# Performance work log

Measured on AMD Instinct MI355X. Metric: run time of the kernel, lower is better.

## Reference

```python
import functools
import jax, jax.numpy as jnp
from jax import lax

D_MODEL = 1024
BATCH = 32
SEQ = 256
DEPTH = 1
DEC_BATCH = 8
DEC_SEQ = 1024
PAST_LEN = 256

GRID_W = 64
N_HEADS = 8
N_KV_HEADS = 2
HEAD_DIM = 64
GROUP = N_HEADS // N_KV_HEADS
ATTN_W = N_HEADS * HEAD_DIM
KV_W = N_KV_HEADS * HEAD_DIM
WINDOW = 128
ATTN_SCALE = HEAD_DIM ** -0.5
ROPE_BASE = 10000.0
ROPE_PAIRS_AXIS = HEAD_DIM // 4
D_RNN = 512
N_RNN_BLOCKS = 8
RNN_BLOCK = D_RNN // N_RNN_BLOCKS
CONV_W = 4
CONV_LEFT = 2
RG_C = 8.0
D_MIX = ATTN_W + D_RNN
D_IN = ATTN_W + 2 * KV_W + 2 * D_RNN
N_MOD = 6
PEER_HEADS = 8
N_KEYS = 128
N_EXPERTS = N_KEYS * N_KEYS
PEER_DQ = 256
PEER_TOPK = 16
PEER_BLOCK = 128
EPS = 1e-6


def rms_norm(x, g):
    xf = x.astype(jnp.float32)
    y = xf * lax.rsqrt(jnp.mean(xf * xf, axis=-1, keepdims=True) + EPS)
    return (y * g.astype(jnp.float32)).astype(x.dtype)


def modulated_norm(x, g, shift, scale):
    return rms_norm(x, g) * (1 + scale) + shift


def adaln_mods(cvec, w_mod, b_mod):
    m = jnp.einsum('...d,de->...e', jax.nn.silu(cvec), w_mod) + b_mod
    return jnp.split(m, N_MOD, axis=-1)


def centred_dwconv(x, conv_w, conv_b):
    S = x.shape[1]
    xp = jnp.pad(x, ((0, 0), (CONV_LEFT, CONV_W - 1 - CONV_LEFT), (0, 0)))
    y = conv_b
    for j in range(CONV_W):
        y = y + xp[:, j:j + S] * conv_w[j]
    return y


def mixer_inputs(h, w_in, conv_w, conv_b):
    B, S = h.shape[:2]
    p = jnp.einsum('bsd,dp->bsp', h, w_in)
    q, k, v, xr, yg = jnp.split(p, [ATTN_W, ATTN_W + KV_W, ATTN_W + 2 * KV_W, ATTN_W + 2 * KV_W + D_RNN], axis=-1)
    q = q.reshape(B, S, N_HEADS, HEAD_DIM)
    k = k.reshape(B, S, N_KV_HEADS, HEAD_DIM)
    v = v.reshape(B, S, N_KV_HEADS, HEAD_DIM)
    xr = centred_dwconv(xr, conv_w, conv_b)
    return q, k, v, xr, yg


def block_diag(x, w):
    xb = x.reshape(x.shape[:-1] + (N_RNN_BLOCKS, RNN_BLOCK))
    return jnp.einsum('bsnc,ncd->bsnd', xb, w).reshape(x.shape)


def _lin_combine(left, right):
    a1, b1 = left
    a2, b2 = right
    return (a1 * a2, a2 * b1 + b2)


def rglru_direction(xr, w_a, b_a, w_i, b_i, lam, h0, reverse):
    xf = xr.astype(jnp.float32)
    r = jax.nn.sigmoid(block_diag(xf, w_a) + b_a)
    gi = jax.nn.sigmoid(block_diag(xf, w_i) + b_i)
    log_a = -RG_C * r * jax.nn.softplus(-lam.astype(jnp.float32))
    a = jnp.exp(log_a)
    b = jnp.sqrt(-jnp.expm1(2.0 * log_a)) * gi * xf
    a_cum, b_cum = lax.associative_scan(_lin_combine, (a, b), reverse=reverse, axis=1)
    return a_cum * h0[:, None, :].astype(jnp.float32) + b_cum


def rglru_mixer(xr, yg, rg_w_a, rg_b_a, rg_w_i, rg_b_i, rg_lambda, h0_f, h0_b):
    hf = rglru_direction(xr, rg_w_a[0], rg_b_a[0], rg_w_i[0], rg_b_i[0], rg_lambda[0], h0_f, False)
    hb = rglru_direction(xr, rg_w_a[1], rg_b_a[1], rg_w_i[1], rg_b_i[1], rg_lambda[1], h0_b, True)
    o = ((hf + hb) * jax.nn.gelu(yg.astype(jnp.float32))).astype(xr.dtype)
    return o, hf[:, -1], hb[:, 0]


def axial_rope(rows):
    row = jnp.repeat(jnp.arange(rows, dtype=jnp.float32), GRID_W)
    col = jnp.tile(jnp.arange(GRID_W, dtype=jnp.float32), rows)
    inv = ROPE_BASE ** (-jnp.arange(ROPE_PAIRS_AXIS, dtype=jnp.float32) / ROPE_PAIRS_AXIS)
    ang = jnp.concatenate([row[:, None] * inv, col[:, None] * inv], axis=-1)
    return jnp.cos(ang), jnp.sin(ang)


def apply_rope(x, cos, sin):
    xf = x.astype(jnp.float32)
    c = cos[None, :, None, :]
    s = sin[None, :, None, :]
    x1, x2 = xf[..., :HEAD_DIM // 2], xf[..., HEAD_DIM // 2:]
    return jnp.concatenate([x1 * c - x2 * s, x2 * c + x1 * s], axis=-1).astype(x.dtype)


def context_attention(q, k, v, sink):
    B, S = q.shape[:2]
    qg = q.reshape(B, S, N_KV_HEADS, GROUP, HEAD_DIM)
    s = jnp.einsum('bqkgd,bckd->bkgqc', qg, k).astype(jnp.float32) * ATTN_SCALE
    sk = jnp.broadcast_to(sink.astype(jnp.float32).reshape(1, N_KV_HEADS, GROUP, 1, 1), s.shape[:-1] + (1,))
    p = jax.nn.softmax(jnp.concatenate([s, sk], axis=-1), axis=-1)[..., :-1]
    o = jnp.einsum('bkgqc,bckd->bqkgd', p.astype(v.dtype), v)
    return o.reshape(B, S, ATTN_W)


def band_blocks(t, nb):
    B = t.shape[0]
    tp = jnp.pad(t, ((0, 0), (WINDOW, WINDOW), (0, 0), (0, 0))).reshape(B, nb + 2, WINDOW, N_KV_HEADS, HEAD_DIM)
    return jnp.concatenate([tp[:, :-2], tp[:, 1:-1], tp[:, 2:]], axis=2)


def latent_attention(q, k, v, sink, *, cos, sin, k_ctx, v_ctx):
    B, S = q.shape[:2]
    nb = S // WINDOW
    q = apply_rope(q, cos, sin)
    k = apply_rope(k, cos, sin)
    qb = q.reshape(B, nb, WINDOW, N_KV_HEADS, GROUP, HEAD_DIM)
    k_band = band_blocks(k, nb)
    v_band = band_blocks(v, nb)
    s_band = jnp.einsum('bnqkgd,bnckd->bkgnqc', qb, k_band).astype(jnp.float32) * ATTN_SCALE
    s_ctx = jnp.einsum('bnqkgd,bckd->bkgnqc', qb, k_ctx).astype(jnp.float32) * ATTN_SCALE
    blk = jnp.arange(nb)[:, None, None]
    qpos = blk * WINDOW + jnp.arange(WINDOW)[None, :, None]
    kpos = (blk - 1) * WINDOW + jnp.arange(3 * WINDOW)[None, None, :]
    mask = (jnp.abs(qpos - kpos) <= WINDOW) & (kpos >= 0) & (kpos < S)
    s_band = jnp.where(mask, s_band, -jnp.inf)
    sk = jnp.broadcast_to(sink.astype(jnp.float32).reshape(1, N_KV_HEADS, GROUP, 1, 1, 1), s_ctx.shape[:-1] + (1,))
    p = jax.nn.softmax(jnp.concatenate([s_band, s_ctx, sk], axis=-1), axis=-1)
    n_band = 3 * WINDOW
    n_ctx = k_ctx.shape[1]
    p_band = p[..., :n_band].astype(v.dtype)
    p_ctx = p[..., n_band:n_band + n_ctx].astype(v.dtype)
    o = (jnp.einsum('bkgnqc,bnckd->bnqkgd', p_band, v_band)
         + jnp.einsum('bkgnqc,bckd->bnqkgd', p_ctx, v_ctx))
    return o.reshape(B, S, ATTN_W)


def peer(h, w_query, sub_keys, u_tab, v_tab):
    B, S, D = h.shape
    xt = h.reshape((B * S) // PEER_BLOCK, PEER_BLOCK, D)

    def retrieve(xb):
        q = jnp.einsum('td,dhq->thq', xb, w_query)
        q1, q2 = jnp.split(q, 2, axis=-1)
        s1 = jnp.einsum('thq,hkq->thk', q1, sub_keys[:, 0]).astype(jnp.float32)
        s2 = jnp.einsum('thq,hkq->thk', q2, sub_keys[:, 1]).astype(jnp.float32)
        v1, i1 = lax.top_k(s1, PEER_TOPK)
        v2, i2 = lax.top_k(s2, PEER_TOPK)
        cand = (v1[..., :, None] + v2[..., None, :]).reshape(PEER_BLOCK, PEER_HEADS, PEER_TOPK * PEER_TOPK)
        cid = (i1[..., :, None] * N_KEYS + i2[..., None, :]).reshape(PEER_BLOCK, PEER_HEADS, PEER_TOPK * PEER_TOPK)
        best, pos = lax.top_k(cand, PEER_TOPK)
        eid = jnp.take_along_axis(cid, pos, axis=-1)
        g = jax.nn.softmax(best, axis=-1)
        u = jnp.take(u_tab, eid, axis=0)
        act = jax.nn.gelu(jnp.einsum('td,thkd->thk', xb, u).astype(jnp.float32))
        vv = jnp.take(v_tab, eid, axis=0)
        return jnp.einsum('thk,thkd->td', (g * act).astype(vv.dtype), vv)

    return lax.map(retrieve, xt).reshape(B, S, D)


def trunk_layer(x, mods, lw, attend, h0_f, h0_b):
    (g_mix, g_ffn, w_in, conv_w, conv_b, rg_w_a, rg_b_a, rg_w_i, rg_b_i, rg_lambda,
     attn_sink, w_out, pq, psk, pu, pv) = lw
    sh1, sc1, ga1, sh2, sc2, ga2 = mods
    h = modulated_norm(x, g_mix, sh1, sc1)
    q, k, v, xr, yg = mixer_inputs(h, w_in, conv_w, conv_b)
    o_att = attend(q, k, v, attn_sink)
    o_rnn, hf, hb = rglru_mixer(xr, yg, rg_w_a, rg_b_a, rg_w_i, rg_b_i, rg_lambda, h0_f, h0_b)
    mix = jnp.concatenate([o_att, o_rnn.astype(o_att.dtype)], axis=-1)
    x = x + ga1 * jnp.einsum('bsm,md->bsd', mix, w_out)
    h2 = modulated_norm(x, g_ffn, sh2, sc2)
    x = x + ga2 * peer(h2, pq, psk, pu, pv)
    return x, k, v, hf, hb


def setup_inputs(seed: int = 0) -> dict:
    key = jax.random.key(seed)
    ks = jax.random.split(key, 32)
    f32 = jnp.float32
    nrm = lambda k, shape, s: jax.random.normal(k, shape, f32) * s
    a0 = jax.random.uniform(ks[13], (DEPTH, 2, D_RNN), f32, 0.9, 0.999)
    sig = a0 ** (1.0 / RG_C)
    rg_lambda = jnp.log(sig) - jnp.log1p(-sig)
    return {
        "x_prompt": nrm(ks[0], (BATCH, SEQ, D_MODEL), 1.0),
        "x_sample": nrm(ks[1], (DEC_BATCH, DEC_SEQ, D_MODEL), 1.0),
        "cache_k": nrm(ks[2], (DEC_BATCH, DEPTH, PAST_LEN, N_KV_HEADS, HEAD_DIM), 1.0),
        "cache_v": nrm(ks[3], (DEC_BATCH, DEPTH, PAST_LEN, N_KV_HEADS, HEAD_DIM), 1.0),
        "state_rnn": nrm(ks[4], (DEC_BATCH, DEPTH, 2, D_RNN), 0.5),
        "c": nrm(ks[5], (DEC_BATCH, D_MODEL), 1.0),
        "c_ctx": nrm(ks[6], (D_MODEL,), 1.0),
        "w_mod": nrm(ks[7], (DEPTH, D_MODEL, N_MOD * D_MODEL), 0.5 * D_MODEL ** -0.5),
        "b_mod": nrm(ks[8], (DEPTH, N_MOD * D_MODEL), 0.02),
        "g_norm_mix": 1.0 + nrm(ks[9], (DEPTH, D_MODEL), 0.1),
        "g_norm_ffn": 1.0 + nrm(ks[10], (DEPTH, D_MODEL), 0.1),
        "w_in": nrm(ks[11], (DEPTH, D_MODEL, D_IN), D_MODEL ** -0.5),
        "conv_w": nrm(ks[12], (DEPTH, CONV_W, D_RNN), CONV_W ** -0.5),
        "conv_b": nrm(ks[14], (DEPTH, D_RNN), 0.02),
        "rg_w_a": nrm(ks[15], (DEPTH, 2, N_RNN_BLOCKS, RNN_BLOCK, RNN_BLOCK), RNN_BLOCK ** -0.5),
        "rg_b_a": nrm(ks[16], (DEPTH, 2, D_RNN), 0.02),
        "rg_w_i": nrm(ks[17], (DEPTH, 2, N_RNN_BLOCKS, RNN_BLOCK, RNN_BLOCK), RNN_BLOCK ** -0.5),
        "rg_b_i": nrm(ks[18], (DEPTH, 2, D_RNN), 0.02),
        "rg_lambda": rg_lambda,
        "attn_sink": nrm(ks[19], (DEPTH, N_HEADS), 0.5),
        "w_out": nrm(ks[20], (DEPTH, D_MIX, D_MODEL), D_MIX ** -0.5),
        "peer_w_query": nrm(ks[21], (DEPTH, D_MODEL, PEER_HEADS, PEER_DQ), D_MODEL ** -0.5),
        "peer_sub_keys": nrm(ks[22], (DEPTH, PEER_HEADS, 2, N_KEYS, PEER_DQ // 2), (PEER_DQ // 2) ** -0.5),
        "peer_u": nrm(ks[23], (DEPTH, N_EXPERTS, D_MODEL), D_MODEL ** -0.5),
        "peer_v": nrm(ks[24], (DEPTH, N_EXPERTS, D_MODEL), PEER_HEADS ** -0.5),
        "g_final": 1.0 + nrm(ks[25], (D_MODEL,), 0.1),
    }


def reference(x_prompt, x_sample, cache_k, cache_v, state_rnn, c, c_ctx, w_mod, b_mod,
              g_norm_mix, g_norm_ffn, w_in, conv_w, conv_b, rg_w_a, rg_b_a, rg_w_i, rg_b_i,
              rg_lambda, attn_sink, w_out, peer_w_query, peer_sub_keys, peer_u, peer_v, g_final):
    n_lat = x_sample.shape[1]
# ... rest of the reference not shown
```

## Files before the change

### kernel.hip

```cpp
#include <hip/hip_runtime.h>
#include <cstdio>
#include <cstdint>

#ifndef MK_DUP
#define MK_DUP -1
#endif
#ifndef MK_DRY_SKIP
#define MK_DRY_SKIP 0
#endif
#ifndef MK_N_LAUNCHES
#define MK_N_LAUNCHES 1
#endif

namespace pg8 {
#define PG8_LAS __attribute__((address_space(3)))
typedef unsigned short bf16_t;
typedef short bf16x8 __attribute__((ext_vector_type(8)));
typedef float f32x4 __attribute__((ext_vector_type(4)));
typedef unsigned u32x4 __attribute__((ext_vector_type(4)));
typedef unsigned u32x2 __attribute__((ext_vector_type(2)));
constexpr int BM = 256, BK = 64, HALF = 128, HTB = HALF * BK * 2, STAGE_BYTES = 8 * HTB, NXCD = 8, WGM = 8;

__host__ __device__ __forceinline__ int lds_byte(int r, int c) { const int st = (r >> 4) * 2 + (c >> 5), rr = r & 15, cc = c & 31, ob = rr * 64 + cc * 2; return st * 1024 + (ob ^ (((ob >> 9) & 1) << 5)); }
__host__ __device__ __forceinline__ void stage_rc(int b, int& R, int& C) { const int st = b / 1024, sb = b % 1024, swz = sb ^ (((sb >> 9) & 1) << 5); R = (st >> 1) * 16 + swz / 64; C = (st & 1) * 32 + (swz % 64) / 2; }
// ... 793 lines not shown
                f32x4 y0 = b0, y1 = b1;
#pragma unroll
                for (int tap = 0; tap < 4; ++tap) { const v4u x = xin[i + tap];
                    y0[0] += wt0[tap][0] * bflo(x.x); y0[1] += wt0[tap][1] * bfhi(x.x); y0[2] += wt0[tap][2] * bflo(x.y); y0[3] += wt0[tap][3] * bfhi(x.y);
                    y1[0] += wt1[tap][0] * bflo(x.z); y1[1] += wt1[tap][1] * bfhi(x.z); y1[2] += wt1[tap][2] * bflo(x.w); y1[3] += wt1[tap][3] * bfhi(x.w); }
                const int tk = 4 * tg + i;
                *(f32x4*)(XC32 + tk * 64 + 8 * c8) = y0; *(f32x4*)(XC32 + tk * 64 + 8 * c8 + 4) = y1;
                v4u w; w.x = pk2(y0[0], y0[1]); w.y = pk2(y0[2], y0[3]); w.z = pk2(y1[0], y1[1]); w.w = pk2(y1[2], y1[3]);
                *(v4u*)(XCB + tk * 128 + ((c8 ^ (tk & 7)) * 16)) = w; }
        }
        if (k + 1 < nchunk) RL_XLOAD((REV ? nchunk - 2 - k : k + 1) * 128);
        __syncthreads();
        if (k > 0 && last_tile && hi == 0) { CARRY[r32] = newcarry[0]; CARRY[32 + r32] = newcarry[1]; }
        const int tkA = 32 * w4 + r32;
#pragma unroll
        for (int chh = 0; chh < 2; ++chh) {
            const int che = chh * 32 + r32;
            float av[16], bv[16], Apre[4], Bpre[4];
            {
                f32x16 ga, gi;
#pragma unroll
                for (int r = 0; r < 16; ++r) { ga[r] = 0.f; gi[r] = 0.f; }
#pragma unroll
                for (int ks = 0; ks < 4; ++ks) {
                    const bf16x8 af = *(const bf16x8*)(XCB + tkA * 128 + (((2 * ks + hi) ^ (tkA & 7)) * 16));
                    const bf16x8 wa = *(const bf16x8*)(WG + che * 128 + (((2 * ks + hi) ^ (che & 7)) * 16));
                    const bf16x8 wi = *(const bf16x8*)(WG + 8192 + che * 128 + (((2 * ks + hi) ^ (che & 7)) * 16));
                    ga = __builtin_amdgcn_mfma_f32_32x32x16_bf16(af, wa, ga, 0, 0, 0);
                    gi = __builtin_amdgcn_mfma_f32_32x32x16_bf16(af, wi, gi, 0, 0, 0);
                }
#pragma unroll
                for (int r = 0; r < 16; ++r) { const int tk2 = 32 * w4 + crow(r, hi); const float x = XC32[tk2 * 64 + che];
                    const float rg = __builtin_amdgcn_rcpf(1.f + __builtin_amdgcn_exp2f(ga[r] + ba[chh])), ig = __builtin_amdgcn_rcpf(1.f + __builtin_amdgcn_exp2f(gi[r] + bi[chh])), a = __builtin_amdgcn_exp2f(rg * sp8[chh]);
                    av[r] = a; bv[r] = __builtin_amdgcn_sqrtf(fmaxf(1.f - a * a, 0.f)) * ig * x;
                    if ((r & 3) == 3) __builtin_amdgcn_sched_barrier(0); }
                float At, Bt;
                scan_prep<REV>(av, bv, hi, Apre, Bpre, At, Bt);
                if (hi == 0) { f32x2 ab; ab.x = At; ab.y = Bt; AGG[chh * 512 + w4 * 64 + che] = ab; }
            }
            __syncthreads();
            {
                float hin = CARRY[che];
                if (!REV) { for (int t2 = 0; t2 < w4; ++t2) { const f32x2 ab = AGG[chh * 512 + t2 * 64 + che]; hin = ab.x * hin + ab.y; } }
                else { for (int t2 = 3; t2 > w4; --t2) { const f32x2 ab = AGG[chh * 512 + t2 * 64 + che]; hin = ab.x * hin + ab.y; } }
                scan_finish<REV>(av, bv, Apre, Bpre, hin, HX + (size_t)(c0 + 32 * w4) * 512 + che, hi);
                if (last_tile) { const f32x2 ab = AGG[chh * 512 + w4 * 64 + che]; newcarry[chh] = ab.x * hin + ab.y; }
            }
        }
    }
#undef RL_XLOAD
    if (!lat && last_tile && hi == 0) { float* o = F.out + O_NEWRNN + (size_t)(seq * 2 + dirh) * 512 + n * 64; o[r32] = newcarry[0]; o[32 + r32] = newcarry[1]; }
}

__device__ __forceinline__ void rnn_unit(Frame& F, bool lat, int seq, int n) {
    const int tid = F.tid;
    const int S = lat ? SEQ_L : SEQ_C, tokbase = lat ? NCTX + seq * SEQ_L : seq * SEQ_C;
    __syncthreads();
    { float* CW = (float*)(F.lds + RL_CW); float* CARRY = (float*)(F.lds + RL_CARRY);
      if (tid < 320) CW[tid] = tid < 256 ? F.in[I_CONVW][(tid >> 6) * 512 + n * 64 + (tid & 63)] : F.in[I_CONVB][n * 64 + (tid - 256)];
      if (tid < 128) CARRY[tid] = lat ? F.in[I_SRNN][(size_t)(seq * 2 + (tid >> 6)) * 512 + n * 64 + (tid & 63)] : 0.f;
      const bf16* rgw = (const bf16*)(F.ws + WS_RGW);
#pragma unroll
      for (int i = 0; i < 4; ++i) { const int q = tid + 512 * i, ch = q & 7, d = (q >> 3) & 63, gate = (q >> 9) & 1, dir = q >> 10;
          const v4u w = *(const v4u*)(rgw + (size_t)((dir * 8 + n) * 2 + gate) * 4096 + d * 64 + ch * 8);
          *(v4u*)(F.lds + RL_WG + dir * 16384 + gate * 8192 + d * 128 + ((ch ^ (d & 7)) * 16)) = w; } }
    __syncthreads();
    if (F.wave < 4) rnn_dir<false>(F, lat, seq, n); else rnn_dir<true>(F, lat, seq, n);
    __syncthreads();
    { const int c4 = tid & 15, tk = tid >> 4;
      const float* HF = (const float*)(F.ws + WS_HF) + (size_t)tokbase * 512 + n * 64 + 4 * c4;
      const float* HB = (const float*)(F.ws + WS_H) + (size_t)tokbase * 512 + n * 64 + 4 * c4;
      const bf16* YG = (const bf16*)(F.ws + WS_YG) + (size_t)tokbase * 512 + n * 64 + 4 * c4;
      bf16* MIX = (bf16*)(F.ws + WS_MIX) + (size_t)tokbase * DM + 512 + n * 64 + 4 * c4;
      for (int t0 = tk; t0 < S; t0 += 32) {
          const f32x4 a = *(const f32x4*)(HF + (size_t)t0 * 512), b = *(const f32x4*)(HB + (size_t)t0 * 512); const v2u y = *(const v2u*)(YG + (size_t)t0 * 512);
          v2u o; o.x = pk2((a[0] + b[0]) * gelu_fast(bflo(y.x)), (a[1] + b[1]) * gelu_fast(bfhi(y.x))); o.y = pk2((a[2] + b[2]) * gelu_fast(bflo(y.y)), (a[3] + b[3]) * gelu_fast(bfhi(y.y)));
          *(v2u*)(MIX + (size_t)t0 * DM) = o; } }
    __syncthreads();
}

#ifndef MK_P3_TYPES
#define MK_P3_TYPES 15
#endif
__device__ __forceinline__ void p3_phase(Frame& F, int types = 15) {
    const int v = F.vcu;
#pragma unroll 1
    for (int i = 0; i < 832; ++i) {
        int type, idx;
        if (F.G == 256) {
            if (v < 64) { if (i > 0) break; type = 0; idx = v; }
            else { if (i >= 6) break; const int j = v - 64, sl = i >> 1, rep = i & 1; type = 1 + sl;
                const bool extra = sl == 0 ? (j < 64) : (sl == 1 ? (j >= 64 && j < 128) : (j >= 128));
                if (rep && !extra) continue; idx = rep ? 192 + (j - 64 * sl) : j; }
        } else { const int it = v + i * F.G; if (it >= 832) break;
            if (it < 64) { type = 0; idx = it; } else if (it < 320) { type = 1; idx = it - 64; } else if (it < 576) { type = 2; idx = it - 320; } else { type = 3; idx = it - 576; } }
        if (!((types >> type) & 1)) continue;
        const bool lat = type < 2;
        Frame L = F; asm volatile("" : "+v"(L.tid)); L.lane = L.tid & 63;
        asm volatile("" : "+s"(L.ws), "+s"(L.out));
        if ((type & 1) == 0) rnn_unit(L, lat, idx >> 3, idx & 7);
        else { if (lat) attn_unit(L, true, idx >> 5, (idx >> 4) & 1, idx & 15); else attn_unit(L, false, idx >> 3, (idx >> 2) & 1, idx & 3); }
    }
}

__device__ __forceinline__ unsigned key16(unsigned b, unsigned idx) { const unsigned s = (b & 0x8000u) ? (~b & 0xffffu) : (b | 0x8000u); return (s << 16) | idx; }
__device__ __forceinline__ float keyval16(unsigned k) { const unsigned s = k >> 16; const unsigned b = (s & 0x8000u) ? (s & 0x7fffu) : (~s & 0xffffu); return bf2f(b); }
__device__ __forceinline__ unsigned sortable32(float f) { const unsigned u = __builtin_bit_cast(unsigned, f); return (u & 0x80000000u) ? ~u : (u | 0x80000000u); }
template <int CTRL> __device__ __forceinline__ unsigned dppu(unsigned v) { return (unsigned)__builtin_amdgcn_update_dpp(0, (int)v, CTRL, 0xf, 0xf, true); }
template <int CTRL> __device__ __forceinline__ float dppf(float v) { return __builtin_bit_cast(float, __builtin_amdgcn_update_dpp(0, __builtin_bit_cast(int, v), CTRL, 0xf, 0xf, true)); }
__device__ __forceinline__ unsigned umax_(unsigned a, unsigned b) { return a > b ? a : b; }
__device__ __forceinline__ unsigned umin_(unsigned a, unsigned b) { return a < b ? a : b; }
__device__ __forceinline__ unsigned rowmax16u(unsigned x) { x = umax_(x, dppu<0xB1>(x)); x = umax_(x, dppu<0x4E>(x)); x = umax_(x, dppu<0x141>(x)); x = umax_(x, dppu<0x140>(x)); return x; }
__device__ __forceinline__ float rowmax16f(float x) { x = fmaxf(x, dppf<0xB1>(x)); x = fmaxf(x, dppf<0x4E>(x)); x = fmaxf(x, dppf<0x141>(x)); x = fmaxf(x, dppf<0x140>(x)); return x; }
__device__ __forceinline__ float rowsum16f(float x) { x += dppf<0xB1>(x); x += dppf<0x4E>(x); x += dppf<0x141>(x); x += dppf<0x140>(x); return x; }
__device__ __forceinline__ int rowsum16i(int x) { x += (int)dppu<0xB1>((unsigned)x); x += (int)dppu<0x4E>((unsigned)x); x += (int)dppu<0x141>((unsigned)x); x += (int)dppu<0x140>((unsigned)x); return x; }
#define CEX(a, b) do { const unsigned _h = umax_(a, b), _l = umin_(a, b); a = _h; b = _l; } while (0)

#ifndef P7_NCH
#define P7_NCH 8
#endif
constexpr int P7_CSH = (P7_NCH == 4 ? 12 : (P7_NCH == 8 ? 11 : (P7_NCH == 16 ? 10 : 9)));
constexpr int P7_WL = 16384;
constexpr int P7_TL = 0, P7_TE = 1024, P7_TG = 3072, P7_LE = 5120, P7_LG = 7168, P7_LSU = 9216, P7_LQ = 11264, P7_H2Q = 12160, P7_HST = 16256;
static_assert(P7_LQ + 512 <= P7_H2Q && (P7_H2Q % 16) == 0 && P7_HST + 16 <= P7_WL && P7_WL * 8 <= RING_BYTES, "P7 LDS map");

__device__ __forceinline__ float tkval(unsigned k) { return __builtin_bit_cast(float, k & 0xffff0000u); }
#define TKX(a, b) do { unsigned hi_, lo_; asm("v_max_f32 %0, %1, %2" : "=v"(hi_) : "v"(a), "v"(b)); asm("v_min_f32 %0, %1, %2" : "=v"(lo_) : "v"(a), "v"(b)); a = hi_; b = lo_; } while (0)
#define TK_SORT16(c) do { TKX(c[0], c[1]); TKX(c[2], c[3]); TKX(c[0], c[2]); TKX(c[1], c[3]); TKX(c[1], c[2]); TKX(c[4], c[5]); TKX(c[6], c[7]); TKX(c[4], c[6]); TKX(c[5], c[7]); TKX(c[5], c[6]); TKX(c[0], c[4]); TKX(c[2], c[6]); TKX(c[2], c[4]); TKX(c[1], c[5]); TKX(c[3], c[7]); TKX(c[3], c[5]); TKX(c[1], c[2]); TKX(c[3], c[4]); TKX(c[5], c[6]); TKX(c[8], c[9]); TKX(c[10], c[11]); TKX(c[8], c[10]); TKX(c[9], c[11]); TKX(c[9], c[10]); TKX(c[12], c[13]); TKX(c[14], c[15]); TKX(c[12], c[14]); TKX(c[13], c[15]); TKX(c[13], c[14]); TKX(c[8], c[12]); TKX(c[10], c[14]); TKX(c[10], c[12]); TKX(c[9], c[13]); TKX(c[11], c[15]); TKX(c[11], c[13]); TKX(c[9], c[10]); TKX(c[11], c[12]); TKX(c[13], c[14]); TKX(c[0], c[8]); TKX(c[4], c[12]); TKX(c[4], c[8]); TKX(c[2], c[10]); TKX(c[6], c[14]); TKX(c[6], c[10]); TKX(c[2], c[4]); TKX(c[6], c[8]); TKX(c[10], c[12]); TKX(c[1], c[9]); TKX(c[5], c[13]); TKX(c[5], c[9]); TKX(c[3], c[11]); TKX(c[7], c[15]); TKX(c[7], c[11]); TKX(c[3], c[5]); TKX(c[7], c[9]); TKX(c[11], c[13]); TKX(c[1], c[2]); TKX(c[3], c[4]); TKX(c[5], c[6]); TKX(c[7], c[8]); TKX(c[9], c[10]); TKX(c[11], c[12]); TKX(c[13], c[14]); } while (0)
#define TK_BITONIC16(c) do { TKX(c[0], c[8]); TKX(c[1], c[9]); TKX(c[2], c[10]); TKX(c[3], c[11]); TKX(c[4], c[12]); TKX(c[5], c[13]); TKX(c[6], c[14]); TKX(c[7], c[15]); TKX(c[0], c[4]); TKX(c[1], c[5]); TKX(c[2], c[6]); TKX(c[3], c[7]); TKX(c[8], c[12]); TKX(c[9], c[13]); TKX(c[10], c[14]); TKX(c[11], c[15]); TKX(c[0], c[2]); TKX(c[1], c[3]); TKX(c[4], c[6]); TKX(c[5], c[7]); TKX(c[8], c[10]); TKX(c[9], c[11]); TKX(c[12], c[14]); TKX(c[13], c[15]); TKX(c[0], c[1]); TKX(c[2], c[3]); TKX(c[4], c[5]); TKX(c[6], c[7]); TKX(c[8], c[9]); TKX(c[10], c[11]); TKX(c[12], c[13]); TKX(c[14], c[15]); } while (0)
__device__ __forceinline__ void topk_stage1(const bf16* SC, int tok0, int lane, unsigned* TL4) {
    const v4u* src = (const v4u*)(SC + (size_t)(tok0 + (lane >> 4)) * 2048 + (lane & 15) * 128);
    unsigned T[16];
#pragma unroll
    for (int ch = 0; ch < 8; ++ch) {
        const v4u r0 = src[2 * ch], r1 = src[2 * ch + 1];
        unsigned c[16];
#pragma unroll
        for (int m = 0; m < 4; ++m) { c[2 * m] = (r0[m] << 16) | (unsigned)(16 * ch + 2 * m); c[2 * m + 1] = (r0[m] & 0xffff0000u) | (unsigned)(16 * ch + 2 * m + 1);
                                      c[8 + 2 * m] = (r1[m] << 16) | (unsigned)(16 * ch + 8 + 2 * m); c[8 + 2 * m + 1] = (r1[m] & 0xffff0000u) | (unsigned)(16 * ch + 8 + 2 * m + 1); }
        TK_SORT16(c);
        if (ch == 0) {
#pragma unroll
            for (int i = 0; i < 16; ++i) T[i] = c[i];
        } else {
#pragma unroll
            for (int i = 0; i < 16; ++i) { unsigned m_; asm("v_max_f32 %0, %1, %2" : "=v"(m_) : "v"(T[i]), "v"(c[15 - i])); T[i] = m_; }
            TK_BITONIC16(T);
        }
    }
    v4u* dst = (v4u*)(TL4 + lane * 16);
#pragma unroll
    for (int q = 0; q < 4; ++q) { v4u o; o.x = T[4 * q]; o.y = T[4 * q + 1]; o.z = T[4 * q + 2]; o.w = T[4 * q + 3]; dst[q] = o; }
}
#define TK_POP4(C, KEEP, it) do { const unsigned m_ = rowmax16u(C[0]); const bool w_ = C[0] == m_; C[0] = w_ ? C[1] : C[0]; C[1] = w_ ? C[2] : C[1]; C[2] = w_ ? C[3] : C[2]; C[3] = w_ ? 0u : C[3]; KEEP = (k == (it)) ? m_ : KEEP; } while (0)
__device__ __forceinline__ void topk_stage2(const unsigned* TL, int lane, const unsigned ctabp, int* oute, float* outg) {
    const int k = lane & 15, row = lane >> 4;
    unsigned ca[4], cb[4];
    const unsigned* LAa = TL + (2 * row) * 16; const unsigned* LBa = TL + (2 * row + 1) * 16;
    const unsigned* LAb = TL + (2 * (4 + row)) * 16; const unsigned* LBb = TL + (2 * (4 + row) + 1) * 16;
#pragma unroll
    for (int s = 0; s < 4; ++s) { const int ij = (int)((ctabp >> (8 * s)) & 0xffu); const bool valid = ij != 255; const int i = (ij >> 4) & 15, j = ij & 15;
        const float sa = tkval(LAa[i]) + tkval(LBa[j]), sb = tkval(LAb[i]) + tkval(LBb[j]);
        ca[s] = valid ? ((sortable32(sa) & 0xffffff00u) | (unsigned)(i * 16 + j)) : 0u; cb[s] = valid ? ((sortable32(sb) & 0xffffff00u) | (unsigned)(i * 16 + j)) : 0u; }
    CEX(ca[0], ca[1]); CEX(ca[2], ca[3]); CEX(ca[0], ca[2]); CEX(ca[1], ca[3]); CEX(ca[1], ca[2]);
    CEX(cb[0], cb[1]); CEX(cb[2], cb[3]); CEX(cb[0], cb[2]); CEX(cb[1], cb[3]); CEX(cb[1], cb[2]);
    unsigned keepa = 0, keepb = 0;
#pragma unroll
    for (int it = 0; it < 16; ++it) { TK_POP4(ca, keepa, it); TK_POP4(cb, keepb, it); }
    {
        const unsigned kaa = LAa[(keepa >> 4) & 15], kba = LBa[keepa & 15], kab = LAb[(keepb >> 4) & 15], kbb = LBb[keepb & 15];
        const float bva = tkval(kaa) + tkval(kba), bvb = tkval(kab) + tkval(kbb);
        const float mxa = rowmax16f(bva), mxb = rowmax16f(bvb); const float exa = __expf(bva - mxa), exb = __expf(bvb - mxb); const float sma = rowsum16f(exa), smb = rowsum16f(exb);
        oute[lane] = (int)((kaa & 127u) * 128u + (kba & 127u)); outg[lane] = exa / sma;
        oute[64 + lane] = (int)((kab & 127u) * 128u + (kbb & 127u)); outg[64 + lane] = exb / smb;
    }
}
#undef TK_POP4

__device__ __forceinline__ void gl16x4(v4u (&r)[4], unsigned voff, const unsigned char* b0, const unsigned char* b1, const unsigned char* b2, const unsigned char* b3) {
    asm volatile("s_nop 4\n\tglobal_load_dwordx4 %0, %4, %5\n\tglobal_load_dwordx4 %1, %4, %6\n\tglobal_load_dwordx4 %2, %4, %7\n\tglobal_load_dwordx4 %3, %4, %8"
                 : "=&v"(r[0]), "=&v"(r[1]), "=&v"(r[2]), "=&v"(r[3]) : "v"(voff), "s"(b0), "s"(b1), "s"(b2), "s"(b3) : "memory");
}
#define P7_VMWAIT(N, R) asm volatile("s_waitcnt vmcnt(" #N ")" : "+v"(R[0]), "+v"(R[1]), "+v"(R[2]), "+v"(R[3]) :: "memory")
__device__ __forceinline__ int mbcnt64(unsigned long long m) { return (int)__builtin_amdgcn_mbcnt_hi((unsigned)(m >> 32), __builtin_amdgcn_mbcnt_lo((unsigned)m, 0u)); }
__device__ __forceinline__ int rfl(int v) { return __builtin_amdgcn_readfirstlane(v); }
__device__ __forceinline__ float rflf(float v) { return __builtin_bit_cast(float, __builtin_amdgcn_readfirstlane(__builtin_bit_cast(int, v))); }

__device__ __forceinline__ void p7_phase(Frame& F, bool dry) {
    const int lane0 = hw_lane(), wave = F.wave;
    if (dry && (MK_DRY_SKIP & 16) && wave >= 4) return;
    unsigned char* wl = F.lds + wave * P7_WL;
    int* TE = (int*)(wl + P7_TE); float* TG = (float*)(wl + P7_TG);
    float* LG = (float*)(wl + P7_LG); float* LSU = (float*)(wl + P7_LSU); unsigned char* H2Q = wl + P7_H2Q; float* HST = (float*)(wl + P7_HST);
    const bf16* SC = (const bf16*)(F.ws + WS_SC); const bf16* H2 = (const bf16*)(F.ws + WS_H);
    const unsigned char* U8 = F.ws + WS_U; const unsigned char* V8 = F.ws + WS_V;
    const float* SU = (const float*)(F.ws + WS_SU); const float* SV = (const float*)(F.ws + WS_SV);
    const float* mods = (const float*)(F.ws + WS_MODS); const float* SSP = (const float*)(F.ws + WS_SSP);
    unsigned ctabp = 0;
#pragma unroll
    for (int s = 0; s < 4; ++s) { const int c = 16 * s + (lane0 & 15); int i, j;
        if (c < 16) { i = 0; j = c; } else if (c < 24) { i = 1; j = c - 16; } else if (c < 29) { i = 2; j = c - 24; } else if (c < 33) { i = 3; j = c - 29; } else if (c < 36) { i = 4; j = c - 33; }
        else if (c < 38) { i = 5; j = c - 36; } else if (c < 40) { i = 6; j = c - 38; } else if (c < 42) { i = 7; j = c - 40; } else if (c < 50) { i = c - 34; j = 0; } else { i = -1; j = 0; }
        ctabp |= (unsigned)(i < 0 ? 255 : i * 16 + j) << (8 * s); }
    const int ntg = NTOK / (F.G * NWAVES * 4);
#pragma unroll 1
    for (int tg = 0; tg < ntg; ++tg) {
        const int tok0 = (F.vcu * ntg + tg) * (NWAVES * 4) + wave * 4;
        int lane = hw_lane(); asm volatile("" : "+v"(lane));
        {
            unsigned* TL4 = (unsigned*)(wl + P7_LE);
            topk_stage1(SC, tok0, lane, TL4);
            v4u ch0, ch1, nh0, nh1;
#define P7_TLOAD(H0, H1, tk) do { H0 = *(const v4u*)(H2 + (size_t)(tk) * DM + 16 * lane); H1 = *(const v4u*)(H2 + (size_t)(tk) * DM + 16 * lane + 8); } while (0)
            P7_TLOAD(ch0, ch1, tok0);
#pragma unroll 1
            for (int s = 0; s < 4; ++s) {
                if (s < 3) P7_TLOAD(nh0, nh1, tok0 + s + 1);
                const int tokc = tok0 + s;
                const f32x4* spp = (const f32x4*)(SSP + (size_t)tokc * 16); const f32x4 q0 = spp[0], q1 = spp[1], q2 = spp[2], q3 = spp[3];
                const float* shp = mods + (size_t)mod_index(tokc) * MODW + 3 * DM + 16 * lane;
                const f32x4 sh0 = *(const f32x4*)(shp), sh1 = *(const f32x4*)(shp + 4), sh2v = *(const f32x4*)(shp + 8), sh3 = *(const f32x4*)(shp + 12);
                unsigned ctab_ = ctabp; asm volatile("" : "+v"(ctab_));
                topk_stage2(TL4 + s * 256, lane, ctab_, TE + s * 128, TG + s * 128);
                const v4u a = ch0, b = ch1;
                const float ssr = ((q0[0] + q0[1]) + (q0[2] + q0[3])) + ((q1[0] + q1[1]) + (q1[2] + q1[3])) + ((q2[0] + q2[1]) + (q2[2] + q2[3])) + ((q3[0] + q3[1]) + (q3[2] + q3[3]));
                const float rstd = 1.f / sqrtf(ssr * (1.f / DM) + EPS);
                float hv[16];
                hv[0] = bflo(a.x); hv[1] = bfhi(a.x); hv[2] = bflo(a.y); hv[3] = bfhi(a.y); hv[4] = bflo(a.z); hv[5] = bfhi(a.z); hv[6] = bflo(a.w); hv[7] = bfhi(a.w);
                hv[8] = bflo(b.x); hv[9] = bfhi(b.x); hv[10] = bflo(b.y); hv[11] = bfhi(b.y); hv[12] = bflo(b.z); hv[13] = bfhi(b.z); hv[14] = bflo(b.w); hv[15] = bfhi(b.w);
#pragma unroll
                for (int i = 0; i < 4; ++i) { hv[i] = hv[i] * rstd + sh0[i]; hv[4 + i] = hv[4 + i] * rstd + sh1[i]; hv[8 + i] = hv[8 + i] * rstd + sh2v[i]; hv[12 + i] = hv[12 + i] * rstd + sh3[i]; }
                float am = 0.f;
#pragma unroll
                for (int i = 0; i < 16; ++i) am = fmaxf(am, fabsf(hv[i]));
                am = wave_max(am);
                const float inv = am > 0.f ? 119.f / am : 0.f;
                if (lane == 0) HST[s] = am * (1.f / 119.f);
                v4u qv;
#pragma unroll
                for (int j = 0; j < 4; ++j) { unsigned w = 0;
#pragma unroll
                    for (int i = 0; i < 4; ++i) { int q = (int)rintf(hv[4 * j + i] * inv); w |= ((unsigned)q & 0xffu) << (8 * i); }
                    qv[j] = w; }
                *(v4u*)(H2Q + s * 1024 + 16 * lane) = qv;
                ch0 = nh0; ch1 = nh1;
            }
#undef P7_TLOAD
        }
        {
            unsigned* LEO = (unsigned*)(wl + P7_LE);
            int ee0[4], ee1[4]; float gg0[4], gg1[4], us0[4], us1[4], vs0[4], vs1[4];
#pragma unroll
            for (int s = 0; s < 4; ++s) { ee0[s] = TE[s * 128 + lane]; ee1[s] = TE[s * 128 + 64 + lane]; gg0[s] = TG[s * 128 + lane]; gg1[s] = TG[s * 128 + 64 + lane]; }
#pragma unroll
            for (int s = 0; s < 4; ++s) { us0[s] = SU[ee0[s]]; us1[s] = SU[ee1[s]]; vs0[s] = SV[ee0[s]]; vs1[s] = SV[ee1[s]]; }
#pragma unroll
            for (int s = 0; s < 4; ++s) { const int e0 = ee0[s], e1 = ee1[s]; const int c0 = e0 >> P7_CSH, c1 = e1 >> P7_CSH; int base = s * 128;
#pragma unroll
                for (int c = 0; c < P7_NCH; ++c) {
                    const unsigned long long m0 = __ballot(c0 == c), m1 = __ballot(c1 == c);
                    const int n0 = __popcll(m0), n = n0 + __popcll(m1);
                    if (c0 == c) { const int p = base + mbcnt64(m0); LEO[p] = (unsigned)e0 << 9; LG[p] = gg0[s] * vs0[s]; LSU[p] = us0[s]; }
                    if (c1 == c) { const int p = base + n0 + mbcnt64(m1); LEO[p] = (unsigned)e1 << 9; LG[p] = gg1[s] * vs1[s]; LSU[p] = us1[s]; }
                    base += n;
                } }
        }
        typedef __attribute__((address_space(1))) v4u GV4;
        if (!(dry && (MK_DRY_SKIP & 1))) {
            int lane_u = hw_lane(); asm volatile("" : "+v"(lane_u));
            const int su = lane_u >> 4, ju = lane_u & 15; const unsigned j16 = 16u * (unsigned)ju;
            const unsigned* LEOs = (const unsigned*)(wl + P7_LE) + su * 128; float* LGs = LG + su * 128; const float* LSUs = LSU + su * 128;
            const unsigned long long u8i = (unsigned long long)U8;
            unsigned hh[2][4], hl[2][4];
#pragma unroll
            for (int i = 0; i < 2; ++i) { const v4u ha = *(const v4u*)(H2Q + su * 1024 + 512 * i + 32 * ju), hb = *(const v4u*)(H2Q + su * 1024 + 512 * i + 32 * ju + 16);
#pragma unroll
                for (int w = 0; w < 4; ++w) { unsigned lo16[2], hi16[2];
#pragma unroll
                    for (int h = 0; h < 2; ++h) { const unsigned d = (w < 2 ? ha : hb)[2 * (w & 1) + h];
                        const unsigned t = ((d & 0x7f7f7f7fu) + 0x08080808u) ^ (d & 0x80808080u);
                        unsigned l = (t & 0x0f0f0f0fu) ^ 0x08080808u, g = (t >> 4) & 0x0f0f0f0fu;
                        l = (l | (l >> 4)) & 0x00ff00ffu; l = (l | (l >> 8)) & 0xffffu; g = (g | (g >> 4)) & 0x00ff00ffu; g = (g | (g >> 8)) & 0xffffu;
                        lo16[h] = l; hi16[h] = g; }
                    hl[i][w] = lo16[0] | (lo16[1] << 16); hh[i][w] = hi16[0] | (hi16[1] << 16); } }
            const float hs = HST[su];
            const bool b0 = (ju & 1) != 0, b1 = (ju & 2) != 0; const int rr = ju & 3;
            v4u A[4][2], B[4][2], C[4][2], D[4][2];
#define P7_ULOAD(R, t) do { const v4u eo_ = *(const v4u*)(LEOs + 4 * (t)); \
            _Pragma("unroll") for (int r = 0; r < 4; ++r) { unsigned o_ = eo_[r] + j16; asm volatile("" : "+v"(o_)); \
                R[r][0] = *(const GV4*)(u8i + o_); R[r][1] = *(const GV4*)(u8i + o_ + 256); } \
            __builtin_amdgcn_sched_barrier(0); } while (0)
#define P7_SCOMP_U(R, t) do { const float su_ = LSUs[4 * (t) + rr], g_ = LGs[4 * (t) + rr]; int p_[4]; \
                _Pragma("unroll") for (int r = 0; r < 4; ++r) { int ah = 0, al = 0; \
                    _Pragma("unroll") for (int i = 0; i < 2; ++i) { _Pragma("unroll") for (int w = 0; w < 4; ++w) { \
                        ah = __builtin_amdgcn_sdot8((int)hh[i][w], (int)R[r][i][w], ah, false); al = __builtin_amdgcn_sdot8((int)hl[i][w], (int)R[r][i][w], al, false); } } \
                    p_[r] = 16 * ah + al; } \
                const int q01 = (b0 ? p_[1] : p_[0]) + (int)dppu<0xB1>((unsigned)(b0 ? p_[0] : p_[1])); const int q23 = (b0 ? p_[3] : p_[2]) + (int)dppu<0xB1>((unsigned)(b0 ? p_[2] : p_[3])); \
                int q_ = (b1 ? q23 : q01) + (int)dppu<0x4E>((unsigned)(b1 ? q01 : q23)); q_ += (int)dppu<0x128>((unsigned)q_); q_ += (int)dppu<0x124>((unsigned)q_); \
                const float dotf = (float)q_ * (hs * su_); LGs[4 * (t) + rr] = g_ * gelu_fast(dotf); } while (0)
            P7_ULOAD(A, 0); P7_ULOAD(B, 1); P7_ULOAD(C, 2);
#pragma unroll 1
            for (int t = 0; t < 28; t += 4) {
                P7_ULOAD(D, t + 3); P7_SCOMP_U(A, t);
                P7_ULOAD(A, t + 4); P7_SCOMP_U(B, t + 1);
                P7_ULOAD(B, t + 5); P7_SCOMP_U(C, t + 2);
                P7_ULOAD(C, t + 6); P7_SCOMP_U(D, t + 3);
                asm volatile("" ::: "memory");
            }
            P7_ULOAD(D, 31); P7_SCOMP_U(A, 28); P7_SCOMP_U(B, 29); P7_SCOMP_U(C, 30); P7_SCOMP_U(D, 31);
#undef P7_SCOMP_U
#undef P7_ULOAD
        }
        float cscale; int sumq8;
        {
            int lane_q = hw_lane(); asm volatile("" : "+v"(lane_q));
            const int sq = lane_q >> 4, jq = lane_q & 15;
            const float* lg = LG + sq * 128 + 8 * jq; const f32x4 c0 = *(const f32x4*)lg, c1 = *(const f32x4*)(lg + 4);
            float m = fmaxf(fmaxf(fmaxf(fabsf(c0[0]), fabsf(c0[1])), fmaxf(fabsf(c0[2]), fabsf(c0[3]))), fmaxf(fmaxf(fabsf(c1[0]), fabsf(c1[1])), fmaxf(fabsf(c1[2]), fabsf(c1[3]))));
            m = rowmax16f(m);
            cscale = m * (1.f / 127.f); const float iv = m > 0.f ? 127.f / m : 0.f;
            v2u w; w.x = 0u; w.y = 0u;
#pragma unroll
            for (int k = 0; k < 4; ++k) { w.x |= ((unsigned)(int)rintf(c0[k] * iv) & 0xffu) << (8 * k); w.y |= ((unsigned)(int)rintf(c1[k] * iv) & 0xffu) << (8 * k); }
            *(v2u*)(wl + P7_LQ + (sq * 32 + 2 * jq) * 4) = w;
            int sq8 = 0;
#pragma unroll
            for (int k = 0; k < 4; ++k) sq8 += (int)rintf(c0[k] * iv) + (int)rintf(c1[k] * iv);
            sumq8 = 8 * rowsum16i(sq8);
        }
        int acc[64];
#pragma unroll
        for (int i = 0; i < 64; ++i) acc[i] = 0;
        if (!(dry && (MK_DRY_SKIP & 2))) {
            int lane_v = hw_lane(); asm volatile("" : "+v"(lane_v));
            const int sv_ = lane_v >> 4, jv = lane_v & 15; const unsigned j16 = 16u * (unsigned)jv;
            const unsigned* LEOs = (const unsigned*)(wl + P7_LE) + sv_ * 128; const int* LQs = (const int*)(wl + P7_LQ) + sv_ * 32;
            const unsigned long long v8i = (unsigned long long)V8;
            v4u A[4][2], B[4][2], C[4][2];
#define P7_VLOAD(R, t) do { const v4u eo_ = *(const v4u*)(LEOs + 4 * (t)); \
            _Pragma("unroll") for (int r = 0; r < 4; ++r) { unsigned o_ = eo_[r] + j16; asm volatile("" : "+v"(o_)); \
                R[r][0] = *(const GV4*)(v8i + o_); R[r][1] = *(const GV4*)(v8i + o_ + 256); } \
            __builtin_amdgcn_sched_barrier(0); } while (0)
#define P7_SCOMP_V(R, t) do { const int cq_ = LQs[(t)]; \
                _Pragma("unroll") for (int i = 0; i < 2; ++i) { _Pragma("unroll") for (int w = 0; w < 4; ++w) { \
                    const unsigned x_ = __builtin_amdgcn_perm(R[1][i][w], R[0][i][w], 0x05010400u), y_ = __builtin_amdgcn_perm(R[1][i][w], R[0][i][w], 0x07030602u); \
                    const unsigned c_ = __builtin_amdgcn_perm(R[3][i][w], R[2][i][w], 0x05010400u), e_ = __builtin_amdgcn_perm(R[3][i][w], R[2][i][w], 0x07030602u); \
                    unsigned tb_[4]; tb_[0] = __builtin_amdgcn_perm(c_, x_, 0x05040100u); tb_[1] = __builtin_amdgcn_perm(c_, x_, 0x07060302u); tb_[2] = __builtin_amdgcn_perm(e_, y_, 0x05040100u); tb_[3] = __builtin_amdgcn_perm(e_, y_, 0x07060302u); \
                    _Pragma("unroll") for (int b = 0; b < 4; ++b) {     \
                        acc[32 * i + 8 * w + 2 * b]     = __builtin_amdgcn_sdot4((int)(tb_[b] & 0x0f0f0f0fu), cq_, acc[32 * i + 8 * w + 2 * b], false); \
                        acc[32 * i + 8 * w + 2 * b + 1] = __builtin_amdgcn_sdot4((int)tb_[b], cq_, acc[32 * i + 8 * w + 2 * b + 1], false); } } } } while (0)
            P7_VLOAD(A, 0); P7_VLOAD(B, 1);
#pragma unroll 1
            for (int t = 0; t < 30; t += 3) {
                P7_VLOAD(C, t + 2); P7_SCOMP_V(A, t);
                P7_VLOAD(A, t + 3); P7_SCOMP_V(B, t + 1);
                P7_VLOAD(B, t + 4); P7_SCOMP_V(C, t + 2);
                asm volatile("" ::: "memory");
            }
            P7_SCOMP_V(A, 30); P7_SCOMP_V(B, 31);
#undef P7_SCOMP_V
#undef P7_VLOAD
        }
        {
            int lane_f = hw_lane(); asm volatile("" : "+v"(lane_f));
            const int sf = lane_f >> 4, jf = lane_f & 15; const int tok = tok0 + sf;
            const bf16* xrow = (const bf16*)(F.ws + WS_X1) + (size_t)tok * DM + 32 * jf;
            const float* ga2 = mods + (size_t)mod_index(tok0) * MODW + 5 * DM + 32 * jf;
            const float* gf = F.in[I_GFINAL] + 32 * jf;
            float xs[64]; float ss = 0.f;
#pragma unroll
            for (int i = 0; i < 2; ++i) {
#pragma unroll
                for (int hh_ = 0; hh_ < 2; ++hh_) { f32x4 gv[4];
                    const v4u xa = *(const v4u*)(xrow + 512 * i + 16 * hh_), xb = *(const v4u*)(xrow + 512 * i + 16 * hh_ + 8);
#pragma unroll
                    for (int q = 0; q < 4; ++q) gv[q] = *(const f32x4*)(ga2 + 512 * i + 16 * hh_ + 4 * q);
// ... 112 lines not shown
```

Measured before the change: 583.4 us.

## Compute PEER top-k stage two for four tokens at once via lane-pair sorting networks

```diff
diff --git a/kernel.hip b/kernel.hip
--- a/kernel.hip
+++ b/kernel.hip
@@ -969,30 +969,79 @@
 #pragma unroll
     for (int q = 0; q < 4; ++q) { v4u o; o.x = T[4 * q]; o.y = T[4 * q + 1]; o.z = T[4 * q + 2]; o.w = T[4 * q + 3]; dst[q] = o; }
 }
-#define TK_POP4(C, KEEP, it) do { const unsigned m_ = rowmax16u(C[0]); const bool w_ = C[0] == m_; C[0] = w_ ? C[1] : C[0]; C[1] = w_ ? C[2] : C[1]; C[2] = w_ ? C[3] : C[2]; C[3] = w_ ? 0u : C[3]; KEEP = (k == (it)) ? m_ : KEEP; } while (0)
-__device__ __forceinline__ void topk_stage2(const unsigned* TL, int lane, const unsigned ctabp, int* oute, float* outg) {
-    const int k = lane & 15, row = lane >> 4;
-    unsigned ca[4], cb[4];
-    const unsigned* LAa = TL + (2 * row) * 16; const unsigned* LBa = TL + (2 * row + 1) * 16;
-    const unsigned* LAb = TL + (2 * (4 + row)) * 16; const unsigned* LBb = TL + (2 * (4 + row) + 1) * 16;
-#pragma unroll
-    for (int s = 0; s < 4; ++s) { const int ij = (int)((ctabp >> (8 * s)) & 0xffu); const bool valid = ij != 255; const int i = (ij >> 4) & 15, j = ij & 15;
-        const float sa = tkval(LAa[i]) + tkval(LBa[j]), sb = tkval(LAb[i]) + tkval(LBb[j]);
-        ca[s] = valid ? ((sortable32(sa) & 0xffffff00u) | (unsigned)(i * 16 + j)) : 0u; cb[s] = valid ? ((sortable32(sb) & 0xffffff00u) | (unsigned)(i * 16 + j)) : 0u; }
-    CEX(ca[0], ca[1]); CEX(ca[2], ca[3]); CEX(ca[0], ca[2]); CEX(ca[1], ca[3]); CEX(ca[1], ca[2]);
-    CEX(cb[0], cb[1]); CEX(cb[2], cb[3]); CEX(cb[0], cb[2]); CEX(cb[1], cb[3]); CEX(cb[1], cb[2]);
-    unsigned keepa = 0, keepb = 0;
-#pragma unroll
-    for (int it = 0; it < 16; ++it) { TK_POP4(ca, keepa, it); TK_POP4(cb, keepb, it); }
+__device__ __forceinline__ void topk_stage2x4(const unsigned* TL4, int lane, int* TE, float* TG) {
+    const int x = lane & 1, lh = lane >> 1;
+    const unsigned long long xm = __ballot(x != 0);
+#define TKSEL(a1, a0) ({ unsigned r_; asm("v_cndmask_b32_e64 %0, %1, %2, %3" : "=v"(r_) : "v"(a0), "v"(a1), "s"(xm)); r_; })
+    const unsigned* LA = TL4 + (2 * lh) * 16; const unsigned* LB = LA + 16;
+    float av[16], bs[8];
     {
-        const unsigned kaa = LAa[(keepa >> 4) & 15], kba = LBa[keepa & 15], kab = LAb[(keepb >> 4) & 15], kbb = LBb[keepb & 15];
-        const float bva = tkval(kaa) + tkval(kba), bvb = tkval(kab) + tkval(kbb);
-        const float mxa = rowmax16f(bva), mxb = rowmax16f(bvb); const float exa = __expf(bva - mxa), exb = __expf(bvb - mxb); const float sma = rowsum16f(exa), smb = rowsum16f(exb);
-        oute[lane] = (int)((kaa & 127u) * 128u + (kba & 127u)); outg[lane] = exa / sma;
-        oute[64 + lane] = (int)((kab & 127u) * 128u + (kbb & 127u)); outg[64 + lane] = exb / smb;
-    }
-}
-#undef TK_POP4
+        unsigned ka[16], kb[16];
+#pragma unroll
+        for (int q = 0; q < 4; ++q) { const v4u a = *(const v4u*)(LA + 4 * q), b = *(const v4u*)(LB + 4 * q);
+            ka[4 * q] = a.x; ka[4 * q + 1] = a.y; ka[4 * q + 2] = a.z; ka[4 * q + 3] = a.w; kb[4 * q] = b.x; kb[4 * q + 1] = b.y; kb[4 * q + 2] = b.z; kb[4 * q + 3] = b.w; }
+#pragma unroll
+        for (int i = 0; i < 16; ++i) av[i] = tkval(ka[i]);
+#pragma unroll
+        for (int m = 0; m < 8; ++m) bs[m] = tkval(TKSEL(kb[2 * m + 1], kb[2 * m]));
+    }
+    const unsigned NEGK = 0xff7fff00u;
+#define TKC(i, m) ((__builtin_bit_cast(unsigned, av[i] + bs[m]) & 0xffffff00u) | (unsigned)(16 * (i) + 2 * (m)) | (unsigned)x)
+    unsigned c[16], d[16];
+    c[0] = TKC(0, 0);
+    c[1] = TKC(0, 1);
+    c[2] = TKC(0, 2);
+    c[3] = TKC(0, 3);
+    c[4] = TKC(0, 4);
+    c[5] = TKC(0, 5);
+    c[6] = TKC(0, 6);
+    c[7] = TKC(0, 7);
+    c[8] = TKC(1, 0);
+    c[9] = TKC(1, 1);
+    c[10] = TKC(1, 2);
+    c[11] = TKC(1, 3);
+    c[12] = TKC(2, 0);
+    c[13] = TKC(2, 1);
+    c[14] = TKSEL(NEGK, TKC(2, 2));
+    c[15] = TKC(3, 0);
+    d[0] = TKC(3, 1);
+    d[1] = TKC(4, 0);
+    d[2] = TKSEL(NEGK, TKC(4, 1));
+    d[3] = TKC(5, 0);
+    d[4] = TKC(6, 0);
+    d[5] = TKC(7, 0);
+    d[6] = TKSEL(NEGK, TKC(8, 0));
+    d[7] = TKSEL(NEGK, TKC(9, 0));
+    d[8] = TKSEL(NEGK, TKC(10, 0));
+    d[9] = TKSEL(NEGK, TKC(11, 0));
+    d[10] = TKSEL(NEGK, TKC(12, 0));
+    d[11] = TKSEL(NEGK, TKC(13, 0));
+    d[12] = TKSEL(NEGK, TKC(14, 0));
+    d[13] = TKSEL(NEGK, TKC(15, 0));
+    d[14] = NEGK; d[15] = NEGK;
+#undef TKC
+    TK_SORT16(c); TK_SORT16(d);
+    unsigned T[16], U[16];
+#pragma unroll
+    for (int i = 0; i < 16; ++i) { unsigned m_; asm("v_max_f32 %0, %1, %2" : "=v"(m_) : "v"(c[i]), "v"(d[15 - i])); T[i] = m_; }
+    TK_BITONIC16(T);
+#pragma unroll
+    for (int i = 0; i < 16; ++i) { const unsigned p_ = dppu<0xB1>(T[15 - i]); unsigned m_; asm("v_max_f32 %0, %1, %2" : "=v"(m_) : "v"(T[i]), "v"(p_)); U[i] = m_; }
+    TK_BITONIC16(U);
+    const float vmax = __builtin_bit_cast(float, U[0] & 0xffffff00u);
+    float ex[8]; unsigned code[8]; float sum = 0.f;
+#pragma unroll
+    for (int m = 0; m < 8; ++m) { const unsigned k_ = TKSEL(U[8 + m], U[m]); code[m] = k_ & 0xffu; ex[m] = __expf(__builtin_bit_cast(float, k_ & 0xffffff00u) - vmax); sum += ex[m]; }
+    sum += dppf<0xB1>(sum);
+    const float inv = 1.f / sum;
+    int eo[8]; float go[8];
+#pragma unroll
+    for (int m = 0; m < 8; ++m) { const unsigned ka_ = LA[code[m] >> 4], kb_ = LB[code[m] & 15u]; eo[m] = (int)((ka_ & 127u) * 128u + (kb_ & 127u)); go[m] = ex[m] * inv; }
+    int* te = TE + 8 * lane; float* tg = TG + 8 * lane;
+    *(v4u*)te = (v4u){(unsigned)eo[0], (unsigned)eo[1], (unsigned)eo[2], (unsigned)eo[3]}; *(v4u*)(te + 4) = (v4u){(unsigned)eo[4], (unsigned)eo[5], (unsigned)eo[6], (unsigned)eo[7]};
+    *(f32x4*)tg = (f32x4){go[0], go[1], go[2], go[3]}; *(f32x4*)(tg + 4) = (f32x4){go[4], go[5], go[6], go[7]};
+#undef TKSEL
+}
 
 __device__ __forceinline__ void gl16x4(v4u (&r)[4], unsigned voff, const unsigned char* b0, const unsigned char* b1, const unsigned char* b2, const unsigned char* b3) {
     asm volatile("s_nop 4\n\tglobal_load_dwordx4 %0, %4, %5\n\tglobal_load_dwordx4 %1, %4, %6\n\tglobal_load_dwordx4 %2, %4, %7\n\tglobal_load_dwordx4 %3, %4, %8"
@@ -1013,12 +1062,6 @@
     const unsigned char* U8 = F.ws + WS_U; const unsigned char* V8 = F.ws + WS_V;
     const float* SU = (const float*)(F.ws + WS_SU); const float* SV = (const float*)(F.ws + WS_SV);
     const float* mods = (const float*)(F.ws + WS_MODS); const float* SSP = (const float*)(F.ws + WS_SSP);
-    unsigned ctabp = 0;
-#pragma unroll
-    for (int s = 0; s < 4; ++s) { const int c = 16 * s + (lane0 & 15); int i, j;
-        if (c < 16) { i = 0; j = c; } else if (c < 24) { i = 1; j = c - 16; } else if (c < 29) { i = 2; j = c - 24; } else if (c < 33) { i = 3; j = c - 29; } else if (c < 36) { i = 4; j = c - 33; }
-        else if (c < 38) { i = 5; j = c - 36; } else if (c < 40) { i = 6; j = c - 38; } else if (c < 42) { i = 7; j = c - 40; } else if (c < 50) { i = c - 34; j = 0; } else { i = -1; j = 0; }
-        ctabp |= (unsigned)(i < 0 ? 255 : i * 16 + j) << (8 * s); }
     const int ntg = NTOK / (F.G * NWAVES * 4);
 #pragma unroll 1
     for (int tg = 0; tg < ntg; ++tg) {
@@ -1027,6 +1070,7 @@
         {
             unsigned* TL4 = (unsigned*)(wl + P7_LE);
             topk_stage1(SC, tok0, lane, TL4);
+            topk_stage2x4(TL4, lane, TE, TG);
             v4u ch0, ch1, nh0, nh1;
 #define P7_TLOAD(H0, H1, tk) do { H0 = *(const v4u*)(H2 + (size_t)(tk) * DM + 16 * lane); H1 = *(const v4u*)(H2 + (size_t)(tk) * DM + 16 * lane + 8); } while (0)
             P7_TLOAD(ch0, ch1, tok0);
@@ -1037,8 +1081,6 @@
                 const f32x4* spp = (const f32x4*)(SSP + (size_t)tokc * 16); const f32x4 q0 = spp[0], q1 = spp[1], q2 = spp[2], q3 = spp[3];
                 const float* shp = mods + (size_t)mod_index(tokc) * MODW + 3 * DM + 16 * lane;
                 const f32x4 sh0 = *(const f32x4*)(shp), sh1 = *(const f32x4*)(shp + 4), sh2v = *(const f32x4*)(shp + 8), sh3 = *(const f32x4*)(shp + 12);
-                unsigned ctab_ = ctabp; asm volatile("" : "+v"(ctab_));
-                topk_stage2(TL4 + s * 256, lane, ctab_, TE + s * 128, TG + s * 128);
                 const v4u a = ch0, b = ch1;
                 const float ssr = ((q0[0] + q0[1]) + (q0[2] + q0[3])) + ((q1[0] + q1[1]) + (q1[2] + q1[3])) + ((q2[0] + q2[1]) + (q2[2] + q2[3])) + ((q3[0] + q3[1]) + (q3[2] + q3[3]));
                 const float rstd = 1.f / sqrtf(ssr * (1.f / DM) + EPS);
```

Result: no change. 574.3 us (-1.6%).
